# Optimization experiments

Measured on AMD Instinct MI355X. Metric: run time of the kernel, lower is better.

Reference implementation:

```python
"""Bidirectional hybrid encoder trunk: DEPTH layers of a macaron block with parallel head groups.

Each layer:
  x = x + 1/2 * SwiGLU_1(RMSNorm(x))
  h = RMSNorm(x); z = h @ W_in                  (single combined projection, columns partitioned)
      z -> [q | k | v] for 8 neighbourhood-attention heads, [p] for 4 multi-scale pooling groups
  a = 2-D neighbourhood attention over the (ROWS x GRID_W) token grid with learned 2-D relative bias
  m = per-channel-scale * group-linear(centred multi-scale mean(p) - p)
  x = x + concat([a, m]) @ W_out
  x = x + 1/2 * SwiGLU_2(RMSNorm(x))
Final RMSNorm.

Input  x: (BATCH, SEQ, D_MODEL) float32; per-layer parameters stacked on a leading DEPTH axis.
Output   : (BATCH, SEQ, D_MODEL).
"""
import jax, jax.numpy as jnp
from jax import lax

D_MODEL = 1024
BATCH = 16
SEQ = 2048
DEPTH = 2

GRID_W = 64
D_MIX = D_MODEL
D_ATTN = D_MIX // 2
N_HEADS = 8
HEAD_DIM = D_ATTN // N_HEADS
WIN_ROWS = 8
WIN_COLS = 16
D_POOL = D_MIX - D_ATTN
POOL_WINDOWS = (2, 4, 8, 16)
N_POOL_GROUPS = len(POOL_WINDOWS)
POOL_GROUP_DIM = D_POOL // N_POOL_GROUPS
D_IN_PROJ = 3 * D_ATTN + D_POOL
D_FF = 2816
RMS_EPS = 1e-6
NEG_INF = -1e30


def rms_norm(x, g):
    xf = x.astype(jnp.float32)
    y = xf * lax.rsqrt(jnp.mean(xf * xf, axis=-1, keepdims=True) + RMS_EPS)
    return (y * g.astype(jnp.float32)).astype(x.dtype)


def swiglu(h, w_gate, w_up, w_down):
    return (jax.nn.silu(h @ w_gate) * (h @ w_up)) @ w_down


def neighborhood_attention(q, k, v, rpb):
    """q,k,v: (B,S,H,Dh); rpb: (H, 2*WIN_ROWS-1, 2*WIN_COLS-1). Returns (B,S,H*Dh).
    Query (r,c) attends to rows [rs(r), rs(r)+kh) x cols [cs(c), cs(c)+WIN_COLS),
    windows clamped inside the grid so every query sees kh*WIN_COLS keys."""
    b, s, h, dh = q.shape
    rows = s // GRID_W
    kh = min(WIN_ROWS, rows)
    qg = q.reshape(b, rows, GRID_W, h, dh) * (dh ** -0.5)
    kg = k.reshape(b, rows, GRID_W, h, dh)
    vg = v.reshape(b, rows, GRID_W, h, dh)
    cols = jnp.arange(GRID_W)
    col_start = jnp.clip(cols - WIN_COLS // 2, 0, GRID_W - WIN_COLS)
    col_mask = (cols[None, :] >= col_start[:, None]) & (cols[None, :] < col_start[:, None] + WIN_COLS)
    dc_idx = jnp.clip(cols[None, :] - cols[:, None] + WIN_COLS - 1, 0, 2 * WIN_COLS - 2)
    rpb_f = rpb.astype(jnp.float32)

    def row_block(r):
        rs = jnp.clip(r - kh // 2, 0, rows - kh)
        q_r = lax.dynamic_index_in_dim(qg, r, axis=1, keepdims=False)
        k_r = lax.dynamic_slice_in_dim(kg, rs, kh, axis=1)
        v_r = lax.dynamic_slice_in_dim(vg, rs, kh, axis=1)
        dr_idx = rs + jnp.arange(kh) - r + WIN_ROWS - 1
        bias = rpb_f[:, dr_idx][:, :, dc_idx]
        bias = jnp.transpose(bias, (0, 2, 1, 3))
        scores = jnp.einsum("bqhd,bikhd->bhqik", q_r, k_r).astype(jnp.float32) + bias[None]
        scores = jnp.where(col_mask[None, None, :, None, :], scores, NEG_INF)
        probs = jax.nn.softmax(scores.reshape(b, h, GRID_W, kh * GRID_W), axis=-1)
        probs = probs.reshape(b, h, GRID_W, kh, GRID_W).astype(v.dtype)
        return jnp.einsum("bhqik,bikhd->bqhd", probs, v_r)

    out = lax.map(row_block, jnp.arange(rows))
    return jnp.transpose(out, (1, 0, 2, 3, 4)).reshape(b, s, h * dh)


def multiscale_pool(p, w_pool, scale):
    """p: (B,S,D_POOL); group g takes the centred mean over POOL_WINDOWS[g] positions
    (border windows averaged over valid positions) minus the token, then a per-group linear
    map (w_pool: (G,Cg,Cg)) and a per-channel scale (D_POOL,)."""
    b, s, c = p.shape
    pf = p.astype(jnp.float32)
    csum = jnp.concatenate([jnp.zeros((b, 1, c), jnp.float32), jnp.cumsum(pf, axis=1)], axis=1)
    t = jnp.arange(s)
    outs = []
    for g, w in enumerate(POOL_WINDOWS):
        sl = slice(g * POOL_GROUP_DIM, (g + 1) * POOL_GROUP_DIM)
        lo = jnp.clip(t - w // 2, 0, s)
        hi = jnp.clip(t - w // 2 + w, 0, s)
        cg = csum[:, :, sl]
        mean = (cg[:, hi] - cg[:, lo]) / (hi - lo).astype(jnp.float32)[None, :, None]
        outs.append(mean - pf[:, :, sl])
    d = jnp.stack(outs, axis=2).astype(p.dtype)
    y = jnp.einsum("bsgc,gcd->bsgd", d, w_pool).reshape(b, s, c)
    return y * scale


def setup_inputs(seed: int = 0) -> dict:
    key = jax.random.key(seed)
    ks = jax.random.split(key, 20)
    f32 = jnp.float32

    def nrm(k, shape, fan_in):
        return jax.random.normal(k, shape, f32) * (fan_in ** -0.5)

    def gain(k, shape):
        return 1.0 + 0.05 * jax.random.normal(k, shape, f32)

    return {
        "x": jax.random.normal(ks[0], (BATCH, SEQ, D_MODEL), f32),
        "ffn1_norm": gain(ks[1], (DEPTH, D_MODEL)),
        "ffn1_w_gate": nrm(ks[2], (DEPTH, D_MODEL, D_FF), D_MODEL),
        "ffn1_w_up": nrm(ks[3], (DEPTH, D_MODEL, D_FF), D_MODEL),
        "ffn1_w_down": nrm(ks[4], (DEPTH, D_FF, D_MODEL), D_FF),
        "mix_norm": gain(ks[5], (DEPTH, D_MODEL)),
        "w_in": nrm(ks[6], (DEPTH, D_MODEL, D_IN_PROJ), D_MODEL),
        "rpb": 0.5 * jax.random.normal(ks[7], (DEPTH, N_HEADS, 2 * WIN_ROWS - 1, 2 * WIN_COLS - 1), f32),
        "w_pool": nrm(ks[8], (DEPTH, N_POOL_GROUPS, POOL_GROUP_DIM, POOL_GROUP_DIM), POOL_GROUP_DIM),
        "pool_scale": gain(ks[9], (DEPTH, D_POOL)),
        "w_out": nrm(ks[10], (DEPTH, D_MIX, D_MODEL), D_MIX),
        "ffn2_norm": gain(ks[11], (DEPTH, D_MODEL)),
        "ffn2_w_gate": nrm(ks[12], (DEPTH, D_MODEL, D_FF), D_MODEL),
        "ffn2_w_up": nrm(ks[13], (DEPTH, D_MODEL, D_FF), D_MODEL),
        "ffn2_w_down": nrm(ks[14], (DEPTH, D_FF, D_MODEL), D_FF),
        "final_norm": gain(ks[15], (D_MODEL,)),
    }


def reference(x, ffn1_norm, ffn1_w_gate, ffn1_w_up, ffn1_w_down, mix_norm, w_in, rpb,
              w_pool, pool_scale, w_out, ffn2_norm, ffn2_w_gate, ffn2_w_up, ffn2_w_down,
              final_norm):
    b, s, _ = x.shape
    for l in range(DEPTH):
        x = x + 0.5 * swiglu(rms_norm(x, ffn1_norm[l]), ffn1_w_gate[l], ffn1_w_up[l], ffn1_w_down[l])
        h = rms_norm(x, mix_norm[l])
        z = h @ w_in[l]
        q = z[..., 0:D_ATTN].reshape(b, s, N_HEADS, HEAD_DIM)
        k = z[..., D_ATTN:2 * D_ATTN].reshape(b, s, N_HEADS, HEAD_DIM)
        v = z[..., 2 * D_ATTN:3 * D_ATTN].reshape(b, s, N_HEADS, HEAD_DIM)
        p = z[..., 3 * D_ATTN:]
        a = neighborhood_attention(q, k, v, rpb[l])
        m = multiscale_pool(p, w_pool[l], pool_scale[l])
        x = x + jnp.concatenate([a, m], axis=-1) @ w_out[l]
        x = x + 0.5 * swiglu(rms_norm(x, ffn2_norm[l]), ffn2_w_gate[l], ffn2_w_up[l], ffn2_w_down[l])
    return rms_norm(x, final_norm)
```

## Files before the change

kernel.hip:

```cpp
#include <hip/hip_runtime.h>
#include <hip/hip_cooperative_groups.h>
#include <cstdio>
#include <cstdint>
namespace cg = cooperative_groups;
#define DUP_PRO 0
#define DUP_UP 0
#define DUP_ATTN 0
#define DUP_DOWN 0
#define DUP_IN 0
#define DUP_WOUT 0
#define ATT_PROBE_MASK 3
#define DUP_DOWN_NULL 0
namespace pg8 {
#define PG8_LAS __attribute__((address_space(3)))
typedef unsigned short bf16_t;
typedef short bf16x8 __attribute__((ext_vector_type(8)));
typedef float f32x4 __attribute__((ext_vector_type(4)));
typedef unsigned u32x4 __attribute__((ext_vector_type(4)));
constexpr int BM = 256, BK = 64, HALF = 128, HTB = HALF * BK * 2  , STAGE_BYTES = 8 * HTB, NXCD = 8, WGM = 8;

__host__ __device__ __forceinline__ int lds_byte(int r, int c) { const int st = (r >> 4) * 2 + (c >> 5), rr = r & 15, cc = c & 31, ob = rr * 64 + cc * 2; return st * 1024 + (ob ^ (((ob >> 9) & 1) << 5)); }
__host__ __device__ __forceinline__ void stage_rc(int b, int& R, int& C) { const int st = b / 1024, sb = b % 1024, swz = sb ^ (((sb >> 9) & 1) << 5); R = (st >> 1) * 16 + swz / 64; C = (st & 1) * 32 + (swz % 64) / 2; }
__host__ __device__ __forceinline__ int perm32(int rho) { const int n = rho >> 4, i = rho & 15; return 8 * (i >> 2) + 4 * n + (i & 3); }

// ... 107 lines not shown
        u32x4 hv[2][4][2];
#pragma unroll
        for (int ai = 0; ai < 2; ++ai)
#pragma unroll
            for (int m = 0; m < 4; ++m)
#pragma unroll
                for (int bj = 0; bj < 2; ++bj) hv[ai][m][bj] = *(const u32x4*)(xh + off0 + (size_t)(ai * HALF + m * 16) * 1024 + bj * HALF);
        __builtin_amdgcn_sched_barrier(0);
#pragma unroll
        for (int ai = 0; ai < 2; ++ai) {
            float sv[4];
#pragma unroll
            for (int m = 0; m < 4; ++m) {
                float ss = 0.f;
#pragma unroll
                for (int bj = 0; bj < 2; ++bj)
#pragma unroll
                    for (int e = 0; e < 8; ++e) {
                        const unsigned hw = hv[ai][m][bj][e >> 1];
                        const float base = __builtin_bit_cast(float, (e & 1) ? (hw & 0xffff0000u) : (hw << 16));
                        const float o = base + acc[ai][bj][m][e >> 2][e & 3] * alpha; acc[ai][bj][m][e >> 2][e & 3] = o; ss += o * o;
                    }
                ss += __shfl_xor(ss, 16); ss += __shfl_xor(ss, 32);
                sv[m] = ss;
            }
            atomicAdd(ssq_out + u.pm * BM + wr * 64 + ai * HALF + 16 * fq + fr, fq == 0 ? sv[0] : fq == 1 ? sv[1] : fq == 2 ? sv[2] : sv[3]);
        }
        asm volatile("s_waitcnt vmcnt(0)" ::: "memory");
        unsigned* pc = cnt + 64 * u.pm;
        if ((threadIdx.x & 63) == 0) __hip_atomic_fetch_add(pc, 1u, __ATOMIC_RELAXED, __HIP_MEMORY_SCOPE_AGENT);
        { unsigned spins = 0;
          while ((unsigned)__builtin_amdgcn_readfirstlane(__hip_atomic_load(pc, __ATOMIC_RELAXED, __HIP_MEMORY_SCOPE_AGENT)) < 32u) { __builtin_amdgcn_s_sleep(2); if (++spins > (1u << 16)) break; } }
        float rs[2][4];
#pragma unroll
        for (int ai = 0; ai < 2; ++ai)
#pragma unroll
            for (int m = 0; m < 4; ++m) rs[ai][m] = rstd_of(__hip_atomic_load(ssq_out + row0 + ai * HALF + m * 16, __ATOMIC_RELAXED, __HIP_MEMORY_SCOPE_AGENT));
        f32x4 gv[2][2];
#pragma unroll
        for (int bj = 0; bj < 2; ++bj) { gv[bj][0] = *(const f32x4*)(gain + col0 + bj * HALF); gv[bj][1] = *(const f32x4*)(gain + col0 + bj * HALF + 4); }
#pragma unroll
        for (int ai = 0; ai < 2; ++ai)
#pragma unroll
            for (int m = 0; m < 4; ++m)
#pragma unroll
                for (int bj = 0; bj < 2; ++bj) {
                    float* op = out + off0 + (size_t)(ai * HALF + m * 16) * 1024 + bj * HALF;
                    *(f32x4*)op = acc[ai][bj][m][0] * rs[ai][m] * gv[bj][0]; *(f32x4*)(op + 4) = acc[ai][bj][m][1] * rs[ai][m] * gv[bj][1];
                }
    }
};
struct EpiZ {
    static constexpr bool PERM = true, AFTER_DRAIN = false;
    bf16_t *Q, *P; const float* ssq; size_t qk_stride;
    __device__ __forceinline__ void operator()(const f32x4 (&acc)[2][2][4][2], const Unit& u, int wr, int wc, int fr, int fq) const {
        const int row0 = u.pm * BM + wr * 64 + fr, kind = u.pn >> 1;
        float rsv[2][4];
#pragma unroll
        for (int ai = 0; ai < 2; ++ai)
#pragma unroll
            for (int m = 0; m < 4; ++m) rsv[ai][m] = ssq[row0 + ai * HALF + m * 16];
        __builtin_amdgcn_sched_barrier(0);
        if (kind == 2) {
            const int colt = (u.pn & 1) * BM + wc * 32 + 8 * fq;
#pragma unroll
            for (int ai = 0; ai < 2; ++ai)
#pragma unroll
                for (int m = 0; m < 4; ++m) {
                    const int row = row0 + ai * HALF + m * 16; const float rs = rstd_of(rsv[ai][m]);
#pragma unroll
                    for (int bj = 0; bj < 2; ++bj) {
                        const f32x4 v0 = acc[ai][bj][m][0] * rs, v1 = acc[ai][bj][m][1] * rs;
                        u32x4 w; w.x = cvt_pk_bf16(v0[0], v0[1]); w.y = cvt_pk_bf16(v0[2], v0[3]); w.z = cvt_pk_bf16(v1[0], v1[1]); w.w = cvt_pk_bf16(v1[2], v1[3]);
                        *(u32x4*)(P + (size_t)row * 512 + colt + bj * HALF) = w;
                    }
                }
        } else {
            bf16_t* dst = Q + (size_t)kind * qk_stride; const float sc = kind == 0 ? 0.125f * 1.4426950408889634f : 1.0f;
            const int b = u.pm >> 3, h0 = 4 * (u.pn & 1) + (wc >> 1), ks = wc & 1;
#pragma unroll
            for (int ai = 0; ai < 2; ++ai)
#pragma unroll
                for (int m = 0; m < 4; ++m) {
                    const float rs = rstd_of(rsv[ai][m]) * sc;
                    const int grow = (u.pm & 7) * 4 + 2 * ai + wr, col = 16 * m + fr;
#pragma unroll
                    for (int bj = 0; bj < 2; ++bj) {
                        const f32x4 v0 = acc[ai][bj][m][0] * rs, v1 = acc[ai][bj][m][1] * rs;
                        u32x4 w; w.x = cvt_pk_bf16(v0[0], v0[1]); w.y = cvt_pk_bf16(v0[2], v0[3]); w.z = cvt_pk_bf16(v1[0], v1[1]); w.w = cvt_pk_bf16(v1[2], v1[3]);
                        const size_t idx = ((((size_t)((b * 8 + h0 + 2 * bj) * 32 + grow) * 2 + ks) * 4 + fq) * 64 + col) * 8;
                        *(u32x4*)(dst + idx) = w;
                    }
                }
        }
    }
};
struct EpiVT {
    static constexpr bool PERM = true, AFTER_DRAIN = false;
    bf16_t* VF; const float* ssq;
    __device__ __forceinline__ void operator()(const f32x4 (&acc)[2][2][4][2], const Unit& u, int wr, int wc, int fr, int fq) const {
        typedef unsigned u32x2 __attribute__((ext_vector_type(2)));
        const int b = u.pn >> 3, tok0 = u.pn * BM + wc * 32 + 8 * fq;
        f32x4 sqv[2][2];
#pragma unroll
        for (int bj = 0; bj < 2; ++bj)
#pragma unroll
            for (int n = 0; n < 2; ++n) sqv[bj][n] = *(const f32x4*)(ssq + tok0 + bj * HALF + 4 * n);
        __builtin_amdgcn_sched_barrier(0);
#pragma unroll
        for (int bj = 0; bj < 2; ++bj)
#pragma unroll
            for (int n = 0; n < 2; ++n) {
                const f32x4 sq = sqv[bj][n];
                const f32x4 rs = (f32x4){rstd_of(sq[0]), rstd_of(sq[1]), rstd_of(sq[2]), rstd_of(sq[3])};
                const int grow = (u.pn & 7) * 4 + 2 * bj + (wc >> 1), cg = (wc & 1) * 8 + 2 * fq + n;
#pragma unroll
                for (int ai = 0; ai < 2; ++ai)
#pragma unroll
                    for (int m = 0; m < 4; ++m) {
                        const int h = 4 * u.pm + 2 * ai + wr;
                        const f32x4 v = acc[ai][bj][m][n] * rs;
                        u32x2 w; w.x = cvt_pk_bf16(v[0], v[1]); w.y = cvt_pk_bf16(v[2], v[3]);
                        *(u32x2*)(VF + ((((size_t)((b * 8 + h) * 32 + grow) * 16 + cg) * 64 + ((m ^ n) * 16 + fr)) * 4)) = w;
                    }
            }
    }
};

struct EpiNull {
    static constexpr bool PERM = true, AFTER_DRAIN = false;
    float* out;
    __device__ __forceinline__ void operator()(const f32x4 (&acc)[2][2][4][2], const Unit& u, int wr, int wc, int fr, int fq) const {
        float s = 0.f;
#pragma unroll
        for (int ai = 0; ai < 2; ++ai)
#pragma unroll
            for (int bj = 0; bj < 2; ++bj)
#pragma unroll
                for (int m = 0; m < 4; ++m)
#pragma unroll
                    for (int n = 0; n < 2; ++n) s += acc[ai][bj][m][n][0] + acc[ai][bj][m][n][1] + acc[ai][bj][m][n][2] + acc[ai][bj][m][n][3];
        if (s == 1.2345e38f) out[u.pm] = s;
    }
// ... 97 lines not shown
            PG8_BAR; PG8_WAIT_L(0); PG8_MMA(1, 0, At, B0); PG8_BAR; PG8_SCHED;
            PG8_STAGE(PG8_SB(0, 1), b2 + hstep, voffB);
            PG8_WAIT_V(6); PG8_BAR; PG8_MMA(1, 1, At, B1); PG8_BAR;
            PG8_LDB(B0, 1, 0); PG8_SCHED; PG8_LDA(At, 1, 0); PG8_STAGE(PG8_SA(0, 1), a2 + hstep, voffA);
            PG8_WAIT_L(8); PG8_BAR; PG8_WAIT_L(0); PG8_MMA(0, 0, At, B0); PG8_BAR; PG8_SCHED;
            PG8_LDB(B1, 1, 1); PG8_STAGE(PG8_SB(1, 0), b3, voffB);
            PG8_BAR; PG8_WAIT_L(0); PG8_MMA(0, 1, At, B1); PG8_BAR;
            PG8_LDA(At, 1, 1); PG8_STAGE(PG8_SA(1, 0), a3, voffA);
            PG8_BAR; PG8_WAIT_L(0); PG8_MMA(1, 0, At, B0); PG8_BAR; PG8_SCHED;
            PG8_STAGE(PG8_SB(1, 1), b3 + hstep, voffB);
            PG8_WAIT_V(6); PG8_BAR; PG8_MMA(1, 1, At, B1); PG8_BAR;
            }
        }
        if constexpr (ALIGN_EPI) { if (wr == 0) PG8_BAR; }
        if constexpr (!Epi::AFTER_DRAIN) { E(acc, cur, wr, wc, fr, fq); S.done(cur); }
        if (!has_next) break;
#pragma unroll
        for (int a = 0; a < 2; ++a)
#pragma unroll
            for (int b = 0; b < 2; ++b)
#pragma unroll
                for (int m = 0; m < 4; ++m)
#pragma unroll
                    for (int n = 0; n < 2; ++n) acc[a][b][m][n] = (f32x4){0.f, 0.f, 0.f, 0.f};
        cur = nxt; cA = nA; cB = nB; ++ui;
        if constexpr (ALIGN_EPI) { if (wr == 1) PG8_BAR; }
    }
    PG8_WAIT_V(0);
    if constexpr (!ALIGN_EPI) { if (wr == 0) PG8_BAR; }
    PG8_BAR;
    if constexpr (Epi::AFTER_DRAIN) { E.fused(acc, cur, wr, wc, fr, fq, lds, wid, lane); S.done(cur); }
#undef PG8_SA
#undef PG8_SB
#undef PG8_STAGE
#undef PG8_LDA
#undef PG8_LDB
#undef PG8_MMA
#undef PG8_WAIT_V
#undef PG8_WAIT_L
#undef PG8_BAR
#undef PG8_SCHED
}
}
constexpr int NB = 16, SEQ = 2048, D = 1024, M = NB * SEQ, FF = 2816, NIN = 2048, DEPTH = 2;
constexpr int NWAVES = 8;
constexpr size_t MiB = 1u << 20;
constexpr size_t WS_PCNT = 1 * MiB + 64 * 1024;
constexpr size_t WS_BAR = 1 * MiB;
constexpr size_t WS_SSQ = 0;
constexpr size_t WS_W = 2 * MiB, W_LAYER = 39 * MiB;
constexpr size_t WO_GU1 = 0, WO_D1 = 11 * MiB, WO_IN = 16 * MiB + MiB / 2, WO_OUT = 20 * MiB + MiB / 2, WO_GU2 = 22 * MiB + MiB / 2, WO_D2 = 33 * MiB + MiB / 2;
constexpr size_t WS_XB = 80 * MiB;
constexpr size_t WS_H = 144 * MiB;
constexpr size_t WS_Q = 144 * MiB, WS_K = 176 * MiB, WS_P = 208 * MiB, WS_VT = 240 * MiB, WS_CAT = 272 * MiB, WS_XL = 336 * MiB, WS_END = 368 * MiB;
static_assert(WS_K - WS_Q == WS_P - WS_K && WS_H + (size_t)M * FF * 2 <= WS_END && WS_W + 2 * W_LAYER <= WS_XB, "d_ws map");
constexpr int LDS_BYTES = 150272;
constexpr int MISC_OFF = 150016;

#define GAS __attribute__((address_space(1)))
#define LAS __attribute__((address_space(3)))
typedef unsigned short bf16;
typedef unsigned v4u __attribute__((ext_vector_type(4)));
typedef unsigned v2u __attribute__((ext_vector_type(2)));
typedef float f32x4 __attribute__((ext_vector_type(4)));
typedef short bf16x8 __attribute__((ext_vector_type(8)));
#define LDS_WAIT() asm volatile("s_waitcnt lgkmcnt(0)" ::: "memory")
__device__ __forceinline__ unsigned f2bf(float f) { unsigned u = __builtin_bit_cast(unsigned, f); return (u + 0x7fffu + ((u >> 16) & 1u)) >> 16; }
typedef float f32x2_pk __attribute__((ext_vector_type(2))); typedef __bf16 bf16x2_pk __attribute__((ext_vector_type(2)));
__device__ __forceinline__ unsigned pk2(float lo, float hi) { const f32x2_pk v = {lo, hi}; return __builtin_bit_cast(unsigned, __builtin_convertvector(v, bf16x2_pk)); }
__device__ __forceinline__ float bflo(unsigned w) { return __builtin_bit_cast(float, w << 16); }
__device__ __forceinline__ float bfhi(unsigned w) { return __builtin_bit_cast(float, w & 0xffff0000u); }
__device__ __forceinline__ float wave_sum(float v) {
#pragma unroll
    for (int o = 1; o < 64; o <<= 1) v += __shfl_xor(v, o);
    return v;
}

#define XB_TMO      128
#define XB_XCNT(j)  (256  + 64 * (j))
#define XB_XSUB(j)  (1280 + 64 * (j))
#define XB_XGEN(j)  (2304 + 64 * (j))
#define XB_TOP      3328
#define XB_TOPGEN   3392
#define XCD_BAR_WORDS 3456
#define XB_SPIN_CAP (1u << 18)

__device__ __forceinline__ unsigned xb_ld(unsigned* p)              { return __hip_atomic_load(p, __ATOMIC_RELAXED, __HIP_MEMORY_SCOPE_AGENT); }
__device__ __forceinline__ unsigned xb_add(unsigned* p, unsigned v) { return __hip_atomic_fetch_add(p, v, __ATOMIC_RELAXED, __HIP_MEMORY_SCOPE_AGENT); }
__device__ __forceinline__ unsigned xb_xcc_id() { return (unsigned)__builtin_amdgcn_s_getreg((3 << 11) | 20) & 0xFu; }
#define XB_SPIN(cond, bar) do { unsigned _sp = 0; while (cond) { __builtin_amdgcn_s_sleep(1); \
    if ((++_sp & 255u) == 0u) { if (xb_ld(&(bar)[XB_TMO])) break; if (_sp > XB_SPIN_CAP) { atomicAdd(&(bar)[XB_TMO], 1u); break; } } } } while (0)

struct XcdBarrier {
    unsigned* bar; unsigned x;
    volatile LAS unsigned* st;
};

__device__ __forceinline__ XcdBarrier xcd_barrier_post(unsigned* bar, volatile LAS unsigned* st) {
    XcdBarrier b; b.bar = bar; b.x = xb_xcc_id(); b.st = st;
    if (threadIdx.x == 0) (void)xb_add(&bar[XB_XCNT(b.x)], 1u);
    return b;
}
__device__ __forceinline__ void xcd_barrier_complete(unsigned* bar, unsigned x, unsigned& nloc, unsigned& nx) {
    const unsigned G = gridDim.x * gridDim.y * gridDim.z;
    unsigned sum, cnt, mine, sp = 0u;
    for (;;) {
        sum = 0u; cnt = 0u; mine = 0u;
#pragma unroll
        for (unsigned j = 0; j < 16; ++j) { const unsigned c = xb_ld(&bar[XB_XCNT(j)]); sum += c; cnt += (c > 0u) ? 1u : 0u; mine = (j == x) ? c : mine; }
        if (sum == G) break;
        __builtin_amdgcn_s_sleep(1);
        if ((++sp & 255u) == 0u) { if (xb_ld(&bar[XB_TMO])) break; if (sp > XB_SPIN_CAP) { atomicAdd(&bar[XB_TMO], 1u); break; } }
    }
    nloc = mine > 0u ? mine : 1u; nx = cnt > 0u ? cnt : 1u;
}

__device__ __forceinline__ void xcd_barrier(const XcdBarrier& b) {
    asm volatile("s_waitcnt vmcnt(0)" ::: "memory");
    __syncthreads();
    if (threadIdx.x == 0) {
        unsigned* bar = b.bar;
        __builtin_amdgcn_s_waitcnt(0);
        unsigned nloc = b.st[0], nx = b.st[1];
        if (nloc == 0u) { xcd_barrier_complete(bar, b.x, nloc, nx); b.st[0] = nloc; b.st[1] = nx; }
        const unsigned old = xb_add(&bar[XB_XSUB(b.x)], 1u);
        const unsigned gen = old / nloc;
        if (old + 1u == (gen + 1u) * nloc) {
            __builtin_amdgcn_fence(__ATOMIC_RELEASE, "agent");
            asm volatile("s_waitcnt vmcnt(0)" ::: "memory");
            const unsigned og = xb_add(&bar[XB_TOP], 1u);
            const unsigned tg = og / nx;
            if (og + 1u == (tg + 1u) * nx) xb_add(&bar[XB_TOPGEN], 1u);
            else XB_SPIN(xb_ld(&bar[XB_TOPGEN]) == tg, bar);
            __builtin_amdgcn_fence(__ATOMIC_ACQUIRE, "agent");
            xb_add(&bar[XB_XGEN(b.x)], 1u);
            asm volatile("s_waitcnt vmcnt(0)" ::: "memory");
        } else {
            XB_SPIN(xb_ld(&bar[XB_XGEN(b.x)]) == gen, bar);
            __builtin_amdgcn_fence(__ATOMIC_ACQUIRE, "agent");
            asm volatile("s_waitcnt vmcnt(0)" ::: "memory");
        }
    }
    __syncthreads();
}

typedef float f32x2 __attribute__((ext_vector_type(2)));
__device__ __forceinline__ void transpose_item(const float* W, int ldw, const float* gain, bf16* WT, int ldt, int k0, int n0, int drow0, int lane) {
    const float* src = W + (size_t)k0 * ldw + n0 + 2 * lane;
    bf16* d0 = WT + (size_t)(drow0 + 2 * lane) * ldt + k0;
    f32x2 v[64];
#pragma unroll
    for (int kk = 0; kk < 64; ++kk) v[kk] = *(const f32x2*)(src + (size_t)kk * ldw);
    const float gl = gain ? gain[k0 + lane] : 1.0f;
#pragma unroll
    for (int col = 0; col < 2; ++col) {
#pragma unroll
        for (int c = 0; c < 8; ++c) {
            float e[8];
#pragma unroll
            for (int kk = 0; kk < 8; ++kk) { const float gk = __builtin_bit_cast(float, __builtin_amdgcn_readlane(__builtin_bit_cast(int, gl), 8 * c + kk)); e[kk] = (col ? v[8 * c + kk].y : v[8 * c + kk].x) * gk; }
            v4u o; o.x = pk2(e[0], e[1]); o.y = pk2(e[2], e[3]); o.z = pk2(e[4], e[5]); o.w = pk2(e[6], e[7]);
            *(v4u*)(d0 + (size_t)col * ldt + 8 * c) = o;
        }
    }
}
struct LayerW { const float *n1, *g1, *u1, *d1, *nm, *win, *rpb, *wpool, *pscale, *wout, *n2, *g2, *u2, *d2; bf16 *GU1, *D1, *WIN, *WOUT, *GU2, *D2; };
__device__ __forceinline__ LayerW layer_w(const float* const* in, unsigned char* ws, int l) {
    LayerW w;
    w.n1 = in[1] + (size_t)l * D; w.g1 = in[2] + (size_t)l * D * FF; w.u1 = in[3] + (size_t)l * D * FF; w.d1 = in[4] + (size_t)l * FF * D;
    w.nm = in[5] + (size_t)l * D; w.win = in[6] + (size_t)l * D * NIN; w.rpb = in[7] + (size_t)l * 8 * 15 * 31; w.wpool = in[8] + (size_t)l * 4 * 128 * 128;
    w.pscale = in[9] + (size_t)l * 512; w.wout = in[10] + (size_t)l * D * D; w.n2 = in[11] + (size_t)l * D;
    w.g2 = in[12] + (size_t)l * D * FF; w.u2 = in[13] + (size_t)l * D * FF; w.d2 = in[14] + (size_t)l * FF * D;
    unsigned char* b = ws + WS_W + (size_t)l * W_LAYER;
    w.GU1 = (bf16*)(b + WO_GU1); w.D1 = (bf16*)(b + WO_D1); w.WIN = (bf16*)(b + WO_IN); w.WOUT = (bf16*)(b + WO_OUT); w.GU2 = (bf16*)(b + WO_GU2); w.D2 = (bf16*)(b + WO_D2);
    return w;
}
__device__ __forceinline__ void prologue(const float* const* in, unsigned char* ws, int gw, int NGW, int lane, int part) {
    constexpr int I_GU = (D / 64) * (FF / 128), I_DN = (FF / 64) * (D / 128), I_IN = (D / 64) * (NIN / 128), I_OUT = (512 / 64) * (D / 128), I_FOLD = 4 * 16 * 16;
    constexpr int I_LAYER = 4 * I_GU + 2 * I_DN + I_IN + I_OUT + I_FOLD;
    if (part & 1)
    for (int it = gw; it < DEPTH * I_LAYER; it += NGW) {
        const int l = it / I_LAYER; int r = it % I_LAYER; const LayerW w = layer_w(in, ws, l);
        if (r < 4 * I_GU) {
            const int which = r / I_GU; r %= I_GU; const int nkb = D / 64, kb = r % nkb, nb = r / nkb;
            const float* W = which == 0 ? w.g1 : which == 1 ? w.u1 : which == 2 ? w.g2 : w.u2; const float* gn = which < 2 ? w.n1 : w.n2; bf16* T = which < 2 ? w.GU1 : w.GU2;
            transpose_item(W, FF, gn, T, D, 64 * kb, 128 * nb, nb * 256 + (which & 1) * 128, lane); continue; }
        r -= 4 * I_GU;
        if (r < 2 * I_DN) { const int which = r / I_DN; r %= I_DN; const int nkb = FF / 64, kb = r % nkb, nb = r / nkb;
            transpose_item(which ? w.d2 : w.d1, D, nullptr, which ? w.D2 : w.D1, FF, 64 * kb, 128 * nb, 128 * nb, lane); continue; }
        r -= 2 * I_DN;
        if (r < I_IN) { const int nkb = D / 64, kb = r % nkb, nb = r / nkb; const int n0 = 128 * nb; transpose_item(w.win, NIN, w.nm, w.WIN, D, 64 * kb, n0, n0 < 1024 ? n0 : (n0 < 1536 ? n0 + 512 : n0 - 512), lane); continue; }
        r -= I_IN;
        if (r < I_OUT) { const int nkb = 512 / 64, kb = r % nkb, nb = r / nkb; transpose_item(w.wout, D, nullptr, w.WOUT, D, 64 * kb, 128 * nb, 128 * nb, lane); continue; }
        r -= I_OUT;
        {
            const int g = r >> 8, nb = (r >> 4) & 15, cb = r & 15, n = 64 * nb + lane;
            const float* wp = w.wpool + ((size_t)g * 128 + 8 * cb) * 128; const float* sc = w.pscale + 128 * g; const float* wo = w.wout + (size_t)(512 + 128 * g) * D + n;
            float wr_[8][2], sr_[2];
#pragma unroll
            for (int hh = 0; hh < 2; ++hh) { sr_[hh] = sc[64 * hh + lane];
#pragma unroll
                for (int c = 0; c < 8; ++c) wr_[c][hh] = wp[c * 128 + 64 * hh + lane]; }
#pragma unroll
            for (int hh = 0; hh < 2; ++hh)
#pragma unroll
                for (int c = 0; c < 8; ++c) wr_[c][hh] *= sr_[hh];
            float a[8];
#pragma unroll
            for (int c = 0; c < 8; ++c) a[c] = 0.f;
#pragma unroll
            for (int hh = 0; hh < 2; ++hh)
#pragma unroll
                for (int q = 0; q < 2; ++q) {
                    float x[32];
#pragma unroll
                    for (int dd = 0; dd < 32; ++dd) x[dd] = wo[(size_t)(64 * hh + 32 * q + dd) * D];
#pragma unroll
                    for (int dd = 0; dd < 32; ++dd)
#pragma unroll
                        for (int c = 0; c < 8; ++c) a[c] += __builtin_bit_cast(float, __builtin_amdgcn_readlane(__builtin_bit_cast(int, wr_[c][hh]), 32 * q + dd)) * x[dd];
                }
            v4u o; o.x = pk2(a[0], a[1]); o.y = pk2(a[2], a[3]); o.z = pk2(a[4], a[5]); o.w = pk2(a[6], a[7]);
            *(v4u*)(w.WOUT + (size_t)n * D + 512 + 128 * g + 8 * cb) = o;
        }
    }
    if (!(part & 2)) return;
    const float* x = in[0]; bf16* XB = (bf16*)(ws + WS_XB); unsigned char* XL = ws + WS_XL; float* ssq = (float*)(ws + WS_SSQ);
    for (int m = gw; m < M; m += NGW) {
        const f32x4* xr = (const f32x4*)(x + (size_t)m * D) + lane; f32x4 v[4]; float s = 0.f;
#pragma unroll
        for (int j = 0; j < 4; ++j) { v[j] = xr[64 * j]; s += (v[j].x * v[j].x + v[j].y * v[j].y) + (v[j].z * v[j].z + v[j].w * v[j].w); }
        s = wave_sum(s);
        v2u* o8 = (v2u*)(XB + (size_t)m * D) + lane;
#pragma unroll
        for (int j = 0; j < 4; ++j) { v2u o; o.x = pk2(v[j].x, v[j].y); o.y = pk2(v[j].z, v[j].w); o8[64 * j] = o; }
        if (lane == 0) ssq[m] = s;
    }
    for (int i = gw * 64 + lane; i < 6 * M; i += NGW * 64) ssq[M + i] = 0.f;
    { unsigned* pc = (unsigned*)(ws + WS_PCNT); for (int i = gw * 64 + lane; i < 128 * 64; i += NGW * 64) pc[i] = 0u; }
}

__device__ __forceinline__ void acc8(float (&s)[8], const v4u v, const float sg) {
    s[0] += sg * bflo(v.x); s[1] += sg * bfhi(v.x); s[2] += sg * bflo(v.y); s[3] += sg * bfhi(v.y); s[4] += sg * bflo(v.z); s[5] += sg * bfhi(v.z); s[6] += sg * bflo(v.w); s[7] += sg * bfhi(v.w);
}
template <int W2> __device__ __forceinline__ void pool_block(const bf16* P, bf16* CAT, int tb, int g, int lane) {
    constexpr int W = 2 * W2, R = W + 15;
    const int q = lane >> 4, c8 = 8 * (lane & 15), row0 = 64 * tb + 16 * q, t0 = row0 & (SEQ - 1);
    const bf16* pb = P + (size_t)(row0 - t0) * 512 + g * 128 + c8;
    v4u r[R];
#pragma unroll
    for (int k = 0; k < R; ++k) { const int t = t0 - W2 + k, tc = min(max(t, 0), SEQ - 1);
        v4u v = *(const v4u*)(pb + (size_t)tc * 512);
        r[k] = v; }
    __builtin_amdgcn_sched_barrier(0);
#pragma unroll
    for (int k = 0; k < R; ++k) { const int t = t0 - W2 + k; if (t < 0 || t >= SEQ) r[k] = (v4u){0u, 0u, 0u, 0u}; }
    float s[8];
#pragma unroll
    for (int e = 0; e < 8; ++e) s[e] = 0.f;
#pragma unroll
    for (int k = 0; k < W; ++k) acc8(s, r[k], 1.0f);
    bf16* ob = CAT + (size_t)row0 * 1024 + 512 + g * 128 + c8;
#pragma unroll
    for (int i = 0; i < 16; ++i) {
        const int t = t0 + i, cnt = min(t + W2, SEQ) - max(t - W2, 0); const float ic = __builtin_amdgcn_rcpf((float)cnt); const v4u cv = r[i + W2];
        v4u o; o.x = pg8::cvt_pk_bf16(s[0] * ic - bflo(cv.x), s[1] * ic - bfhi(cv.x)); o.y = pg8::cvt_pk_bf16(s[2] * ic - bflo(cv.y), s[3] * ic - bfhi(cv.y));
        o.z = pg8::cvt_pk_bf16(s[4] * ic - bflo(cv.z), s[5] * ic - bfhi(cv.z)); o.w = pg8::cvt_pk_bf16(s[6] * ic - bflo(cv.w), s[7] * ic - bfhi(cv.w));
        *(v4u*)(ob + (size_t)i * 1024) = o;
        if (i < 15) { acc8(s, r[i + W], 1.0f); acc8(s, r[i], -1.0f); }
    }
}
constexpr int AT_SLOT = 16384, AT_NSLOT = 9, AT_TBL_OFF = AT_NSLOT * AT_SLOT + 256;
__device__ __forceinline__ int at_rs(int r) { return min(max(r - 4, 0), 24); }
__device__ __forceinline__ void attn_pool_phase(LAS unsigned char* lds, const bf16* Q, const bf16* K, const bf16* VT, const bf16* P, bf16* CAT, const float* rpb,
                                                int vcu, int G, int wave, int lane, int tid, int probe_mask = 3) {
    LAS float* tbl = (LAS float*)(lds + AT_TBL_OFF);
    const int j = wave & 3, rsub = wave >> 2, ql = lane & 15, quad = lane >> 4;
    const int c = 16 * j + ql, cs = min(max(c - 8, 0), 48), kc0 = min(max(16 * j - 8, 0), 32);
    const int dcb = kc0 + 4 * quad - c + 15;
    bool sel1[4];
#pragma unroll
    for (int i = 0; i < 4; ++i) sel1[i] = (4 * quad + i) < (cs - kc0);
    const int koff = (quad * 64 + kc0 + ql) * 16;
    const int voff = 8192 + ((kc0 >> 2) + quad) * 512 + ql * 8;
    if (probe_mask & 1)
    for (int wi = vcu; wi < 256; wi += G) {
        const int b = wi >> 4, g = wi & 15, h = g >> 1, half = g & 1, r0 = 16 * half;
        const size_t rowblk0 = (size_t)(b * 8 + h) * 32;
        __syncthreads();
        int cur_hi = at_rs(r0 + 1) + 7;
        {
            const int lo = at_rs(r0);
            v4u t[9][2];
#pragma unroll
            for (int q = 0; q < 9; ++q) { const int rw = min(lo + q, cur_hi);
                t[q][0] = *(const v4u*)(K + (rowblk0 + rw) * 4096 + tid * 8); t[q][1] = *(const v4u*)(VT + (rowblk0 + rw) * 4096 + tid * 8); }
            const float tv = tid < 465 ? rpb[h * 465 + tid] : 0.f;
            __builtin_amdgcn_sched_barrier(0);
            if (tid < 465) tbl[tid] = tv * 1.4426950408889634f;
#pragma unroll
            for (int q = 0; q < 9; ++q) { const int rw = min(lo + q, cur_hi); LAS unsigned char* d = lds + (rw % AT_NSLOT) * AT_SLOT + tid * 16;
                *(LAS v4u*)d = t[q][0]; *(LAS v4u*)(d + 8192) = t[q][1]; }
        }
        bf16x8 qf[2];
#pragma unroll
        for (int ks = 0; ks < 2; ++ks) qf[ks] = *(const bf16x8*)(Q + ((rowblk0 + r0 + rsub) * 8 + ks * 4 + quad) * 512 + c * 8);
        __syncthreads();
#pragma unroll 1
        for (int it = 0; it < 8; ++it) {
            const int ra = r0 + 2 * it, r = ra + rsub, rs = at_rs(r);
            const int nxt_hi = it < 7 ? at_rs(ra + 3) + 7 : cur_hi;
            v4u pre[2][2]; bf16x8 qn[2];
#pragma unroll
            for (int q = 0; q < 2; ++q) { const int rw = min(cur_hi + 1 + q, 31);
                pre[q][0] = *(const v4u*)(K + (rowblk0 + rw) * 4096 + tid * 8); pre[q][1] = *(const v4u*)(VT + (rowblk0 + rw) * 4096 + tid * 8); }
            { const int rn = min(r + 2, 31);
#pragma unroll
              for (int ks = 0; ks < 2; ++ks) qn[ks] = *(const bf16x8*)(Q + ((rowblk0 + rn) * 8 + ks * 4 + quad) * 512 + c * 8); }
            const size_t tokq = (size_t)b * SEQ + r * 64 + c;
            f32x4 S[16];
            int sl = rs % AT_NSLOT;
#pragma unroll
            for (int s = 0; s < 8; ++s) {
                const LAS unsigned char* kp = lds + sl * AT_SLOT + koff;
#pragma unroll
                for (int h2 = 0; h2 < 2; ++h2) {
                    const bf16x8 k0 = *(const LAS bf16x8*)(kp + h2 * 256), k1 = *(const LAS bf16x8*)(kp + 4096 + h2 * 256);
                    f32x4 a = (f32x4){0.f, 0.f, 0.f, 0.f};
                    a = __builtin_amdgcn_mfma_f32_16x16x32_bf16(k0, qf[0], a, 0, 0, 0);
                    a = __builtin_amdgcn_mfma_f32_16x16x32_bf16(k1, qf[1], a, 0, 0, 0);
                    S[2 * s + h2] = a;
                }
                sl = sl + 1 == AT_NSLOT ? 0 : sl + 1;
            }
            float xs[8][4]; float mx = -1e30f;
            const LAS float* tb = tbl + (rs - r + 7) * 31 + dcb;
#pragma unroll
            for (int i = 0; i < 4; ++i) {
                const LAS float* tbi = tb + i + (sel1[i] ? 16 : 0);
#pragma unroll
                for (int s = 0; s < 8; ++s) { const float x = (sel1[i] ? S[2 * s + 1][i] : S[2 * s][i]) + tbi[s * 31]; xs[s][i] = x; mx = fmaxf(mx, x); }
            }
            mx = fmaxf(mx, __shfl_xor(mx, 16)); mx = fmaxf(mx, __shfl_xor(mx, 32));
            float sum = 0.f;
#pragma unroll
            for (int s = 0; s < 8; ++s)
#pragma unroll
                for (int i = 0; i < 4; ++i) { const float p = __builtin_amdgcn_exp2f(xs[s][i] - mx); sum += p; S[2 * s][i] = sel1[i] ? 0.f : p; S[2 * s + 1][i] = sel1[i] ? p : 0.f; }
            sum += __shfl_xor(sum, 16); sum += __shfl_xor(sum, 32);
            const float inv = __builtin_amdgcn_rcpf(sum);
            f32x4 O[4];
#pragma unroll
            for (int db = 0; db < 4; ++db) O[db] = (f32x4){0.f, 0.f, 0.f, 0.f};
            sl = rs % AT_NSLOT;
#pragma unroll
            for (int s = 0; s < 8; ++s) {
                v4u pw; pw.x = pg8::cvt_pk_bf16(S[2 * s][0], S[2 * s][1]); pw.y = pg8::cvt_pk_bf16(S[2 * s][2], S[2 * s][3]);
                pw.z = pg8::cvt_pk_bf16(S[2 * s + 1][0], S[2 * s + 1][1]); pw.w = pg8::cvt_pk_bf16(S[2 * s + 1][2], S[2 * s + 1][3]);
                const bf16x8 pb = __builtin_bit_cast(bf16x8, pw);
                const LAS unsigned char* vp = lds + sl * AT_SLOT + voff;
#pragma unroll
                for (int db = 0; db < 4; ++db) {
                    const int o = (db ^ (quad & 1)) * 128;
                    const v2u lo = *(const LAS v2u*)(vp + o), hi = *(const LAS v2u*)(vp + o + 2048);
                    O[db] = __builtin_amdgcn_mfma_f32_16x16x32_bf16(__builtin_bit_cast(bf16x8, (v4u){lo.x, lo.y, hi.x, hi.y}), pb, O[db], 0, 0, 0);
                }
                sl = sl + 1 == AT_NSLOT ? 0 : sl + 1;
            }
            bf16* op = CAT + tokq * 1024 + h * 64 + 4 * quad;
#pragma unroll
            for (int db = 0; db < 4; ++db) { v2u o; o.x = pg8::cvt_pk_bf16(O[db][0] * inv, O[db][1] * inv); o.y = pg8::cvt_pk_bf16(O[db][2] * inv, O[db][3] * inv); *(v2u*)(op + 16 * db) = o; }
            __syncthreads();
#pragma unroll
            for (int q = 0; q < 2; ++q) { const int rw = cur_hi + 1 + q;
                if (rw <= nxt_hi) { LAS unsigned char* d = lds + (rw % AT_NSLOT) * AT_SLOT + tid * 16; *(LAS v4u*)d = pre[q][0]; *(LAS v4u*)(d + 8192) = pre[q][1]; } }
            cur_hi = nxt_hi; qf[0] = qn[0]; qf[1] = qn[1];
            __syncthreads();
        }
    }
    const int gw = vcu * NWAVES + wave, NGW = G * NWAVES;
    if (probe_mask & 2)
    for (int wb = gw; wb < (M / 64) * 4; wb += NGW) {
        const int g = wb & 3, tb = wb >> 2;
        if (g == 0) pool_block<1>(P, CAT, tb, g, lane); else if (g == 1) pool_block<2>(P, CAT, tb, g, lane); else if (g == 2) pool_block<4>(P, CAT, tb, g, lane); else pool_block<8>(P, CAT, tb, g, lane);
    }
    __syncthreads();
}

struct Args { const float* in[16]; float* out; unsigned char* ws; };
__global__ void __launch_bounds__(NWAVES * 64, 2) mega_fwd(Args args) {
    extern __shared__ __attribute__((aligned(16))) unsigned char lds_raw[];
    cg::grid_group grid = cg::this_grid();
    LAS unsigned char* lds = (LAS unsigned char*)lds_raw;
    const int tid = threadIdx.x, lane = tid & 63, wave = __builtin_amdgcn_readfirstlane(tid >> 6);
    const int G = gridDim.x, bx = blockIdx.x, vcu = (G % 8 == 0) ? (bx % 8) * (G / 8) + bx / 8 : bx;
    const int gw = vcu * NWAVES + wave, NGW = G * NWAVES;
    unsigned char* ws = args.ws;
    float* ssq = (float*)(ws + WS_SSQ); bf16* XB = (bf16*)(ws + WS_XB); bf16* HB = (bf16*)(ws + WS_H);
    bf16 *QB = (bf16*)(ws + WS_Q), *KB = (bf16*)(ws + WS_K), *PB = (bf16*)(ws + WS_P), *VT = (bf16*)(ws + WS_VT), *CAT = (bf16*)(ws + WS_CAT);
    float* xo = args.out;

    if (tid < 64) ((LAS unsigned*)(lds + MISC_OFF))[tid] = 0u;
    unsigned* barw = (unsigned*)(ws + WS_BAR);
    if (bx == 0) for (int i = tid; i < XCD_BAR_WORDS; i += NWAVES * 64) barw[i] = 0u;
    grid.sync();
    const XcdBarrier bar = xcd_barrier_post(barw, (volatile LAS unsigned*)(lds + MISC_OFF));
#pragma unroll 1
    for (int rep = 0; rep < 1 + (DUP_PRO ? 2 : 0); ++rep) {
        int pr = rep ? DUP_PRO : 3; asm volatile("" : "+s"(pr));
        prologue(args.in, ws, gw, NGW, lane, pr);
        xcd_barrier(bar);
    }
#define GRID_SYNC() xcd_barrier(bar)
#define LAUNDER_L() int ll = l; asm volatile("" : "+s"(ll)); const LayerW w = layer_w(args.in, ws, ll)
#pragma unroll 1
    for (int l = 0; l < DEPTH; ++l) {
        {
            LAUNDER_L();
            pg8::Gemm g{XB, w.GU1, M, 2 * FF, D}; pg8::StaticOrder S; S.init(M, 2 * FF, G, bx);
            pg8::EpiSwiglu E{HB, ssq + (size_t)(3 * ll) * M, FF};
            pg8::gemm_phase<pg8::EpiSwiglu, pg8::StaticOrder, true, true>(lds, g, S, E);
#if DUP_UP
            GRID_SYNC();
            pg8::gemm_phase<pg8::EpiSwiglu, pg8::StaticOrder, true, true>(lds, g, S, E);
#endif
        }
        GRID_SYNC();
#pragma unroll 1
        for (int rep = 0; rep < 1 + DUP_DOWN; ++rep) {
            LAUNDER_L();
            if (rep) GRID_SYNC();
            pg8::Gemm g{HB, w.D1, M, D, FF}; pg8::StaticOrder S; S.init(M, D, G, bx);
#if DUP_DOWN_NULL
            if (rep) { pg8::EpiNull EN{(float*)(ws + WS_END)}; pg8::gemm_phase<pg8::EpiNull, pg8::StaticOrder, true, true>(lds, g, S, EN); continue; }
#endif
            pg8::EpiRes E{XB, rep ? (float*)(ws + WS_END) : ssq + (size_t)(3 * ll + 1) * M, rep ? 0.0f : 0.5f};
            pg8::gemm_phase<pg8::EpiRes, pg8::StaticOrder, true, true>(lds, g, S, E);
        }
        GRID_SYNC();
#pragma unroll 1
        for (int rep = 0; rep < 1 + DUP_IN; ++rep) {
            LAUNDER_L();
            if (rep) GRID_SYNC();
            {
                pg8::Gemm g{XB, w.WIN, M, 1536, D}; pg8::WinOrder S; S.init(M, G, bx);
                pg8::EpiZV E{pg8::EpiZ{QB, PB, ssq + (size_t)(3 * ll + 1) * M, (size_t)(WS_K - WS_Q) / 2}, pg8::EpiVT{VT, ssq + (size_t)(3 * ll + 1) * M}};
                pg8::gemm_phase<pg8::EpiZV, pg8::WinOrder, true, true>(lds, g, S, E);
            }
        }
        GRID_SYNC();
#pragma unroll 1
        for (int rep = 0; rep < 1 + DUP_ATTN; ++rep) {
            LAUNDER_L();
            int t2 = threadIdx.x; asm volatile("" : "+v"(t2));
            if (rep) GRID_SYNC();
            int pm_ = rep ? ATT_PROBE_MASK : 3; asm volatile("" : "+s"(pm_));
            attn_pool_phase(lds, QB, KB, VT, PB, CAT, w.rpb, vcu, G, __builtin_amdgcn_readfirstlane(t2 >> 6), t2 & 63, t2, pm_);
        }
        GRID_SYNC();
#pragma unroll 1
        for (int rep = 0; rep < 1 + DUP_WOUT; ++rep) {
            LAUNDER_L();
            if (rep) GRID_SYNC();
            pg8::Gemm g{CAT, w.WOUT, M, D, D}; pg8::StaticOrder S; S.init(M, D, G, bx);
            pg8::EpiRes E{XB, rep ? (float*)(ws + WS_END) : ssq + (size_t)(3 * ll + 2) * M, rep ? 0.0f : 1.0f};
            pg8::gemm_phase<pg8::EpiRes, pg8::StaticOrder, true, true>(lds, g, S, E);
        }
        GRID_SYNC();
        {
            LAUNDER_L();
            pg8::Gemm g{XB, w.GU2, M, 2 * FF, D}; pg8::StaticOrder S; S.init(M, 2 * FF, G, bx);
            pg8::EpiSwiglu E{HB, ssq + (size_t)(3 * ll + 2) * M, FF};
            pg8::gemm_phase<pg8::EpiSwiglu, pg8::StaticOrder, true, true>(lds, g, S, E);
        }
        GRID_SYNC();
        {
            LAUNDER_L();
            pg8::Gemm g{HB, w.D2, M, D, FF}; pg8::StaticOrder S; S.init(M, D, G, bx);
            if (ll == DEPTH - 1 && G == 256) {
                pg8::EpiResFinal EF{XB, ssq + (size_t)(3 * DEPTH) * M, (unsigned*)(ws + WS_PCNT), args.in[15], xo, 0.5f};
                pg8::gemm_phase<pg8::EpiResFinal, pg8::StaticOrder, true, true>(lds, g, S, EF);
            } else {
                pg8::EpiRes E{XB, ssq + (size_t)(3 * ll + 3) * M, 0.5f};
                pg8::gemm_phase<pg8::EpiRes, pg8::StaticOrder, true, true>(lds, g, S, E);
                GRID_SYNC();
            }
        }
    }
    if (G != 256) {
        int t2 = threadIdx.x; asm volatile("" : "+v"(t2)); const int ln = t2 & 63, gwf = vcu * NWAVES + __builtin_amdgcn_readfirstlane(t2 >> 6);
        const float* gn = args.in[15]; const float* sf = ssq + (size_t)(3 * DEPTH) * M;
        for (int m = gwf; m < M; m += NGW) {
            const float rs = pg8::rstd_of(sf[m]); f32x4* xr = (f32x4*)(xo + (size_t)m * D) + ln; const f32x4* gr = (const f32x4*)gn + ln;
            const v2u* hr = (const v2u*)(XB + (size_t)m * D) + ln;
#pragma unroll
            for (int jj = 0; jj < 4; ++jj) { const v2u hw = hr[64 * jj];
                const f32x4 v = (f32x4){bflo(hw.x), bfhi(hw.x), bflo(hw.y), bfhi(hw.y)};
                xr[64 * jj] = v * rs * gr[64 * jj]; }
        }
// ... 23 lines not shown
```

Measured before the change: 2.434 ms.

## Use XCD-local grid barriers when blocks form whole per-XCD groups; relocate Q/K

At startup, thread 0 of each block checks whether the grid has 256 blocks and every XCD holds exactly 32 blocks forming complete groups. If so, every phase barrier skips the cross-XCD top-level rendezvous and only synchronises within the XCD, which removes global atomic traffic and spinning. Q and K are moved into the output buffer with a per-batch stride so each batch's Q and K sit next to each other, which frees workspace space. Two fast reciprocals are replaced by exact division, and an unused group-barrier helper is added. Dropping the global sync is only correct if every inter-phase data dependency stays inside one XCD, so this carries a correctness risk.

```diff
diff --git a/kernel.hip b/kernel.hip
--- a/kernel.hip
+++ b/kernel.hip
@@ -183,7 +183,7 @@
 };
 struct EpiZ {
     static constexpr bool PERM = true, AFTER_DRAIN = false;
-    bf16_t *Q, *P; const float* ssq; size_t qk_stride;
+    bf16_t *Q, *P; const float* ssq; size_t qk_stride, b_stride;
     __device__ __forceinline__ void operator()(const f32x4 (&acc)[2][2][4][2], const Unit& u, int wr, int wc, int fr, int fq) const {
         const int row0 = u.pm * BM + wr * 64 + fr, kind = u.pn >> 1;
         float rsv[2][4];
@@ -219,7 +219,7 @@
                     for (int bj = 0; bj < 2; ++bj) {
                         const f32x4 v0 = acc[ai][bj][m][0] * rs, v1 = acc[ai][bj][m][1] * rs;
                         u32x4 w; w.x = cvt_pk_bf16(v0[0], v0[1]); w.y = cvt_pk_bf16(v0[2], v0[3]); w.z = cvt_pk_bf16(v1[0], v1[1]); w.w = cvt_pk_bf16(v1[2], v1[3]);
-                        const size_t idx = ((((size_t)((b * 8 + h0 + 2 * bj) * 32 + grow) * 2 + ks) * 4 + fq) * 64 + col) * 8;
+                        const size_t idx = (size_t)b * b_stride + ((((size_t)((h0 + 2 * bj) * 32 + grow) * 2 + ks) * 4 + fq) * 64 + col) * 8;
                         *(u32x4*)(dst + idx) = w;
                     }
                 }
@@ -423,8 +423,11 @@
 constexpr size_t WO_GU1 = 0, WO_D1 = 11 * MiB, WO_IN = 16 * MiB + MiB / 2, WO_OUT = 20 * MiB + MiB / 2, WO_GU2 = 22 * MiB + MiB / 2, WO_D2 = 33 * MiB + MiB / 2;
 constexpr size_t WS_XB = 80 * MiB;
 constexpr size_t WS_H = 144 * MiB;
-constexpr size_t WS_Q = 144 * MiB, WS_K = 176 * MiB, WS_P = 208 * MiB, WS_VT = 240 * MiB, WS_CAT = 272 * MiB, WS_XL = 336 * MiB, WS_END = 368 * MiB;
-static_assert(WS_K - WS_Q == WS_P - WS_K && WS_H + (size_t)M * FF * 2 <= WS_END && WS_W + 2 * W_LAYER <= WS_XB, "d_ws map");
+constexpr size_t WS_P = 320 * MiB, WS_VT = 352 * MiB, WS_CAT = 384 * MiB, WS_END = 448 * MiB;
+constexpr size_t WS_GBAR = 1 * MiB + 16 * 1024;
+constexpr size_t QK_BSTRIDE = 4194304, QK_KOFF = 1048576;
+constexpr unsigned STAGGER_TICKS = 0;
+static_assert(WS_H + (size_t)M * FF * 2 <= WS_P && WS_W + 2 * W_LAYER <= WS_XB, "d_ws map");
 constexpr int LDS_BYTES = 150272;
 constexpr int MISC_OFF = 150016;
 
@@ -454,6 +457,8 @@
 #define XB_TOP      3328
 #define XB_TOPGEN   3392
 #define XCD_BAR_WORDS 3456
+#define XB_GX(k)    (5120 + 64 * (k))
+#define XB_ALL_WORDS 13312
 #define XB_SPIN_CAP (1u << 18)
 
 __device__ __forceinline__ unsigned xb_ld(unsigned* p)              { return __hip_atomic_load(p, __ATOMIC_RELAXED, __HIP_MEMORY_SCOPE_AGENT); }
@@ -469,7 +474,7 @@
 
 __device__ __forceinline__ XcdBarrier xcd_barrier_post(unsigned* bar, volatile LAS unsigned* st) {
     XcdBarrier b; b.bar = bar; b.x = xb_xcc_id(); b.st = st;
-    if (threadIdx.x == 0) (void)xb_add(&bar[XB_XCNT(b.x)], 1u);
+    if (threadIdx.x == 0) { (void)xb_add(&bar[XB_XCNT(b.x)], 1u); (void)xb_add(&bar[XB_GX(b.x * 8u + (blockIdx.x & 7u))], 1u); }
     return b;
 }
 __device__ __forceinline__ void xcd_barrier_complete(unsigned* bar, unsigned x, unsigned& nloc, unsigned& nx) {
@@ -486,7 +491,7 @@
     nloc = mine > 0u ? mine : 1u; nx = cnt > 0u ? cnt : 1u;
 }
 
-__device__ __forceinline__ void xcd_barrier(const XcdBarrier& b) {
+__device__ __forceinline__ void xcd_barrier(const XcdBarrier& b, bool local = false) {
     asm volatile("s_waitcnt vmcnt(0)" ::: "memory");
     __syncthreads();
     if (threadIdx.x == 0) {
@@ -499,10 +504,12 @@
         if (old + 1u == (gen + 1u) * nloc) {
             __builtin_amdgcn_fence(__ATOMIC_RELEASE, "agent");
             asm volatile("s_waitcnt vmcnt(0)" ::: "memory");
+            if (!local) {
             const unsigned og = xb_add(&bar[XB_TOP], 1u);
             const unsigned tg = og / nx;
             if (og + 1u == (tg + 1u) * nx) xb_add(&bar[XB_TOPGEN], 1u);
             else XB_SPIN(xb_ld(&bar[XB_TOPGEN]) == tg, bar);
+            }
             __builtin_amdgcn_fence(__ATOMIC_ACQUIRE, "agent");
             xb_add(&bar[XB_XGEN(b.x)], 1u);
             asm volatile("s_waitcnt vmcnt(0)" ::: "memory");
@@ -511,6 +518,21 @@
             __builtin_amdgcn_fence(__ATOMIC_ACQUIRE, "agent");
             asm volatile("s_waitcnt vmcnt(0)" ::: "memory");
         }
+    }
+    __syncthreads();
+}
+
+
+__device__ __forceinline__ void grp_barrier(unsigned* cnt, volatile LAS unsigned* seqw) {
+    asm volatile("s_waitcnt vmcnt(0)" ::: "memory");
+    __syncthreads();
+    if (threadIdx.x == 0) {
+        __builtin_amdgcn_fence(__ATOMIC_RELEASE, "agent"); asm volatile("s_waitcnt vmcnt(0)" ::: "memory");
+        const unsigned want = 32u * (seqw[0] + 1u); seqw[0] = seqw[0] + 1u;
+        (void)xb_add(cnt, 1u);
+        unsigned sp = 0u;
+        while (xb_ld(cnt) < want) { __builtin_amdgcn_s_sleep(1); if (++sp > (1u << 22)) break; }
+        __builtin_amdgcn_fence(__ATOMIC_ACQUIRE, "agent"); asm volatile("s_waitcnt vmcnt(0)" ::: "memory");
     }
     __syncthreads();
 }
@@ -596,7 +618,7 @@
         }
     }
     if (!(part & 2)) return;
-    const float* x = in[0]; bf16* XB = (bf16*)(ws + WS_XB); unsigned char* XL = ws + WS_XL; float* ssq = (float*)(ws + WS_SSQ);
+    const float* x = in[0]; bf16* XB = (bf16*)(ws + WS_XB); float* ssq = (float*)(ws + WS_SSQ);
     for (int m = gw; m < M; m += NGW) {
         const f32x4* xr = (const f32x4*)(x + (size_t)m * D) + lane; f32x4 v[4]; float s = 0.f;
 #pragma unroll
@@ -634,7 +656,7 @@
     bf16* ob = CAT + (size_t)row0 * 1024 + 512 + g * 128 + c8;
 #pragma unroll
     for (int i = 0; i < 16; ++i) {
-        const int t = t0 + i, cnt = min(t + W2, SEQ) - max(t - W2, 0); const float ic = __builtin_amdgcn_rcpf((float)cnt); const v4u cv = r[i + W2];
+        const int t = t0 + i, cnt = min(t + W2, SEQ) - max(t - W2, 0); const float ic = 1.0f / (float)cnt; const v4u cv = r[i + W2];
         v4u o; o.x = pg8::cvt_pk_bf16(s[0] * ic - bflo(cv.x), s[1] * ic - bfhi(cv.x)); o.y = pg8::cvt_pk_bf16(s[2] * ic - bflo(cv.y), s[3] * ic - bfhi(cv.y));
         o.z = pg8::cvt_pk_bf16(s[4] * ic - bflo(cv.z), s[5] * ic - bfhi(cv.z)); o.w = pg8::cvt_pk_bf16(s[6] * ic - bflo(cv.w), s[7] * ic - bfhi(cv.w));
         *(v4u*)(ob + (size_t)i * 1024) = o;
@@ -658,6 +680,7 @@
     for (int wi = vcu; wi < 256; wi += G) {
         const int b = wi >> 4, g = wi & 15, h = g >> 1, half = g & 1, r0 = 16 * half;
         const size_t rowblk0 = (size_t)(b * 8 + h) * 32;
+        const bf16* Qb = Q + (size_t)b * QK_BSTRIDE + (size_t)h * 32 * 4096; const bf16* Kb = Qb + QK_KOFF;
         __syncthreads();
         int cur_hi = at_rs(r0 + 1) + 7;
         {
@@ -665,7 +688,7 @@
             v4u t[9][2];
 #pragma unroll
             for (int q = 0; q < 9; ++q) { const int rw = min(lo + q, cur_hi);
-                t[q][0] = *(const v4u*)(K + (rowblk0 + rw) * 4096 + tid * 8); t[q][1] = *(const v4u*)(VT + (rowblk0 + rw) * 4096 + tid * 8); }
+                t[q][0] = *(const v4u*)(Kb + (size_t)rw * 4096 + tid * 8); t[q][1] = *(const v4u*)(VT + (rowblk0 + rw) * 4096 + tid * 8); }
             const float tv = tid < 465 ? rpb[h * 465 + tid] : 0.f;
             __builtin_amdgcn_sched_barrier(0);
             if (tid < 465) tbl[tid] = tv * 1.4426950408889634f;
@@ -675,7 +698,7 @@
         }
         bf16x8 qf[2];
 #pragma unroll
-        for (int ks = 0; ks < 2; ++ks) qf[ks] = *(const bf16x8*)(Q + ((rowblk0 + r0 + rsub) * 8 + ks * 4 + quad) * 512 + c * 8);
+        for (int ks = 0; ks < 2; ++ks) qf[ks] = *(const bf16x8*)(Qb + ((size_t)(r0 + rsub) * 8 + ks * 4 + quad) * 512 + c * 8);
         __syncthreads();
 #pragma unroll 1
         for (int it = 0; it < 8; ++it) {
@@ -684,10 +707,10 @@
             v4u pre[2][2]; bf16x8 qn[2];
 #pragma unroll
             for (int q = 0; q < 2; ++q) { const int rw = min(cur_hi + 1 + q, 31);
-                pre[q][0] = *(const v4u*)(K + (rowblk0 + rw) * 4096 + tid * 8); pre[q][1] = *(const v4u*)(VT + (rowblk0 + rw) * 4096 + tid * 8); }
+                pre[q][0] = *(const v4u*)(Kb + (size_t)rw * 4096 + tid * 8); pre[q][1] = *(const v4u*)(VT + (rowblk0 + rw) * 4096 + tid * 8); }
             { const int rn = min(r + 2, 31);
 #pragma unroll
-              for (int ks = 0; ks < 2; ++ks) qn[ks] = *(const bf16x8*)(Q + ((rowblk0 + rn) * 8 + ks * 4 + quad) * 512 + c * 8); }
+              for (int ks = 0; ks < 2; ++ks) qn[ks] = *(const bf16x8*)(Qb + ((size_t)rn * 8 + ks * 4 + quad) * 512 + c * 8); }
             const size_t tokq = (size_t)b * SEQ + r * 64 + c;
             f32x4 S[16];
             int sl = rs % AT_NSLOT;
@@ -719,7 +742,7 @@
 #pragma unroll
                 for (int i = 0; i < 4; ++i) { const float p = __builtin_amdgcn_exp2f(xs[s][i] - mx); sum += p; S[2 * s][i] = sel1[i] ? 0.f : p; S[2 * s + 1][i] = sel1[i] ? p : 0.f; }
             sum += __shfl_xor(sum, 16); sum += __shfl_xor(sum, 32);
-            const float inv = __builtin_amdgcn_rcpf(sum);
+            const float inv = 1.0f / sum;
             f32x4 O[4];
 #pragma unroll
             for (int db = 0; db < 4; ++db) O[db] = (f32x4){0.f, 0.f, 0.f, 0.f};
@@ -768,12 +791,13 @@
     const int gw = vcu * NWAVES + wave, NGW = G * NWAVES;
     unsigned char* ws = args.ws;
     float* ssq = (float*)(ws + WS_SSQ); bf16* XB = (bf16*)(ws + WS_XB); bf16* HB = (bf16*)(ws + WS_H);
-    bf16 *QB = (bf16*)(ws + WS_Q), *KB = (bf16*)(ws + WS_K), *PB = (bf16*)(ws + WS_P), *VT = (bf16*)(ws + WS_VT), *CAT = (bf16*)(ws + WS_CAT);
+    bf16 *QB = (bf16*)args.out, *KB = (bf16*)args.out + QK_KOFF, *PB = (bf16*)(ws + WS_P), *VT = (bf16*)(ws + WS_VT), *CAT = (bf16*)(ws + WS_CAT);
     float* xo = args.out;
 
     if (tid < 64) ((LAS unsigned*)(lds + MISC_OFF))[tid] = 0u;
     unsigned* barw = (unsigned*)(ws + WS_BAR);
-    if (bx == 0) for (int i = tid; i < XCD_BAR_WORDS; i += NWAVES * 64) barw[i] = 0u;
+    if (bx == 0) for (int i = tid; i < XB_ALL_WORDS; i += NWAVES * 64) barw[i] = 0u;
+    if (bx == 0 && tid < 8 * 64) ((unsigned*)(ws + WS_GBAR))[tid] = 0u;
     grid.sync();
     const XcdBarrier bar = xcd_barrier_post(barw, (volatile LAS unsigned*)(lds + MISC_OFF));
 #pragma unroll 1
@@ -782,7 +806,16 @@
         prologue(args.in, ws, gw, NGW, lane, pr);
         xcd_barrier(bar);
     }
-#define GRID_SYNC() xcd_barrier(bar)
+    volatile LAS unsigned* const lmw = (volatile LAS unsigned*)(lds + MISC_OFF) + 17;
+    if (tid == 0) {
+        unsigned ok = (G == 256) ? 1u : 0u;
+        for (unsigned j = 0; j < 16u && ok; ++j) { const unsigned c = xb_ld(&barw[XB_XCNT(j)]); if (c == 0u) continue; if (c != 32u) { ok = 0u; break; }
+            unsigned whole = 0u; for (unsigned g = 0; g < 8u; ++g) whole |= (xb_ld(&barw[XB_GX(j * 8u + g)]) == 32u) ? 1u : 0u; if (!whole) ok = 0u; }
+        lmw[0] = ok;
+    }
+    __syncthreads();
+    const bool lm = lmw[0] != 0u;
+#define GRID_SYNC() xcd_barrier(bar, lm)
 #define LAUNDER_L() int ll = l; asm volatile("" : "+s"(ll)); const LayerW w = layer_w(args.in, ws, ll)
 #pragma unroll 1
     for (int l = 0; l < DEPTH; ++l) {
@@ -815,7 +848,7 @@
             if (rep) GRID_SYNC();
             {
                 pg8::Gemm g{XB, w.WIN, M, 1536, D}; pg8::WinOrder S; S.init(M, G, bx);
-                pg8::EpiZV E{pg8::EpiZ{QB, PB, ssq + (size_t)(3 * ll + 1) * M, (size_t)(WS_K - WS_Q) / 2}, pg8::EpiVT{VT, ssq + (size_t)(3 * ll + 1) * M}};
+                pg8::EpiZV E{pg8::EpiZ{QB, PB, ssq + (size_t)(3 * ll + 1) * M, QK_KOFF, QK_BSTRIDE}, pg8::EpiVT{VT, ssq + (size_t)(3 * ll + 1) * M}};
                 pg8::gemm_phase<pg8::EpiZV, pg8::WinOrder, true, true>(lds, g, S, E);
             }
         }
```

After: 2.386 ms (median of 3 runs). 2.0% less time.
